# Kernel tuning notes

Hardware: AMD Instinct MI355X
Metric: run time of the kernel (lower is better)

The kernel has to match this reference:

```python
import jax, jax.numpy as jnp
from jax import lax
import numpy as np

D_MODEL = 1024
BATCH = 1
SEQ = 16384
DEPTH = 2
DEC_BATCH = 32
DEC_SEQ = 8
PAST_LEN = 16384

D_CONV = 3 * D_MODEL // 8
CONV_WIDTH = 31
CONV_STATE = CONV_WIDTH - 1
HEAD_DIM = 64
DIL_GROUPS = ((128, 1), (512, 4), (2048, 16))
HEADS_PER_GROUP = 4
N_HEADS = HEADS_PER_GROUP * len(DIL_GROUPS)
D_ATTN = N_HEADS * HEAD_DIM
Q_BLOCK = 128
N_BUCKETS = 32
MAX_DISTANCE = 2048
D_SGU = 3 * D_MODEL // 8
SGU_GROUPS = 4
CHUNK = 128
D_POOL = 3 * D_MODEL // 8
POOL_WINDOWS = (2, 4, 8, 16)
POOL_STATE = max(POOL_WINDOWS) - 1
D_FF = ((8 * D_MODEL // 3 + 255) // 256) * 256
D_PLE = 256
N_BRANCH = 4
SPLITS = (2 * D_CONV,
          2 * D_CONV + D_ATTN,
          2 * D_CONV + 2 * D_ATTN,
          2 * D_CONV + 3 * D_ATTN,
          2 * D_CONV + 3 * D_ATTN + 2 * D_SGU,
          2 * D_CONV + 3 * D_ATTN + 2 * D_SGU + D_POOL)
D_IN = SPLITS[-1] + N_BRANCH * D_MODEL
EPS = 1e-6
NEG_INF = -1e30


def _rmsnorm(x, g):
    xf = x.astype(jnp.float32)
    y = xf * lax.rsqrt(jnp.mean(xf * xf, axis=-1, keepdims=True) + EPS)
    return (y * g.astype(jnp.float32)).astype(x.dtype)


def _layernorm(x, g, b):
    xf = x.astype(jnp.float32)
    mu = jnp.mean(xf, axis=-1, keepdims=True)
    xc = xf - mu
    y = xc * lax.rsqrt(jnp.mean(xc * xc, axis=-1, keepdims=True) + 1e-5)
    return (y * g.astype(jnp.float32) + b.astype(jnp.float32)).astype(x.dtype)


def _t5_bucket(dist):
    max_exact = N_BUCKETS // 2
    d = np.asarray(dist)
    large = max_exact + (np.log(np.maximum(d, 1) / max_exact)
                         / np.log(MAX_DISTANCE / max_exact)
                         * (N_BUCKETS - max_exact)).astype(np.int64)
    large = np.minimum(large, N_BUCKETS - 1)
    return np.where(d < max_exact, d, large).astype(np.int32)


def _dilated_attention(q, k, v, qidx, offsets, bias):
    B, T, H, hd = q.shape
    qb = Q_BLOCK if T % Q_BLOCK == 0 else T
    nb = T // qb
    offs = jnp.asarray(offsets, jnp.int32)
    bias_t = bias.T.astype(jnp.float32)
    scale = HEAD_DIM ** -0.5

    def block(args):
        qblk, qi = args
        idx = qi[:, None] - offs[None, :]
        valid = idx >= 0
        idx = jnp.maximum(idx, 0)
        kg = jnp.take(k, idx, axis=1)
        vg = jnp.take(v, idx, axis=1)
        s = jnp.einsum("bqhd,bqkhd->bqhk", qblk, kg).astype(jnp.float32) * scale + bias_t
        s = jnp.where(valid[None, :, None, :], s, NEG_INF)
        m = jnp.max(s, axis=-1, keepdims=True)
        p = jnp.exp(s - m)
        den = jnp.sum(p, axis=-1, keepdims=True)
        o = jnp.einsum("bqhk,bqkhd->bqhd", p, vg.astype(jnp.float32)) / den
        return o, (m + jnp.log(den))[..., 0]

    qs = q.reshape(B, nb, qb, H, hd).swapaxes(0, 1)
    qis = qidx.reshape(nb, qb)
    o, lse = lax.map(block, (qs, qis))
    return o.swapaxes(0, 1).reshape(B, T, H, hd), lse.swapaxes(0, 1).reshape(B, T, H)


def _layer(x, pe, prev_conv, prev_pool, prev_kv, pos0, lp, rel_bias):
    B, T, _ = x.shape
    dt = x.dtype
    h = _rmsnorm(x, lp["norm_mix"])
    z = h @ lp["w_in"]
    za, zq, zk, zv, zc, zd, zg = jnp.split(z, SPLITS, axis=-1)

    a, b = jnp.split(za, 2, axis=-1)
    glu = a * jax.nn.sigmoid(b)
    ext = jnp.concatenate([prev_conv.astype(dt), glu], axis=1)
    cv = lax.conv_general_dilated(ext, lp["conv_w"][:, None, :].astype(dt), (1,), "VALID",
                                  dimension_numbers=("NWC", "WIO", "NWC"),
                                  feature_group_count=D_CONV) + lp["conv_b"]
    cv = jax.nn.silu(_layernorm(cv, lp["conv_ln_g"], lp["conv_ln_b"]))
    br_a = cv @ lp["w_a_out"]
    new_conv = ext[:, ext.shape[1] - CONV_STATE:]

    q = _rmsnorm(zq.reshape(B, T, N_HEADS, HEAD_DIM), lp["q_norm"])
    k = _rmsnorm(zk.reshape(B, T, N_HEADS, HEAD_DIM), lp["k_norm"])
    v = zv.reshape(B, T, N_HEADS, HEAD_DIM)
    outs, lses, new_kv = [], [], []
    for gi, (win, dil) in enumerate(DIL_GROUPS):
        hs = slice(gi * HEADS_PER_GROUP, (gi + 1) * HEADS_PER_GROUP)
        kv_new = jnp.stack([k[:, :, hs], v[:, :, hs]], axis=2)
        L = prev_kv[gi].shape[1]
        kv_ext = jnp.concatenate([prev_kv[gi].astype(dt), kv_new], axis=1)
        offsets = dil * np.arange(win // dil + 1)
        bias = rel_bias[_t5_bucket(offsets)][:, hs]
        qidx = L + jnp.arange(T, dtype=jnp.int32)
        o, lse = _dilated_attention(q[:, :, hs], kv_ext[:, :, 0], kv_ext[:, :, 1], qidx, offsets, bias)
        outs.append(o)
        lses.append(lse)
        keep = L if L > 0 else min(win, T)
        new_kv.append(kv_ext[:, kv_ext.shape[1] - keep:])
    alpha = jax.nn.softmax(jnp.stack(lses, axis=0), axis=0)
    o = jnp.sum(alpha[..., None] * jnp.stack(outs, axis=0), axis=0)
    br_b = o.reshape(B, T, HEADS_PER_GROUP * HEAD_DIM).astype(dt) @ lp["w_b_out"]

    u, vv = jnp.split(zc, 2, axis=-1)
    vv = _layernorm(vv, lp["sgu_ln_g"], lp["sgu_ln_b"])
    cl = min(T, CHUNK)
    nc = T // cl
    tril = np.tril(np.ones((cl, cl), dtype=bool))
    ws = jnp.where(tril[None], lp["sgu_w"][:, :cl, :cl], 0)
    vr = vv.reshape(B, nc, cl, SGU_GROUPS, D_SGU // SGU_GROUPS)
    sv = jnp.einsum("gij,bcjgd->bcigd", ws, vr) + lp["sgu_b"][:, :cl].T[None, None, :, :, None]
    br_c = (u * sv.reshape(B, T, D_SGU)) @ lp["w_c_out"]

    P = POOL_STATE
    ext_d = jnp.concatenate([prev_pool.astype(dt), zd], axis=1)
    xf = ext_d.astype(jnp.float32)
    S = jnp.concatenate([jnp.zeros((B, 1, D_POOL), jnp.float32), jnp.cumsum(xf, axis=1)], axis=1)
    pos = pos0 + jnp.arange(T)
    cur = xf[:, P:]
    gw = D_POOL // len(POOL_WINDOWS)
    parts = []
    for j, w in enumerate(POOL_WINDOWS):
        cs = slice(j * gw, (j + 1) * gw)
        win_sum = S[:, P + 1:P + 1 + T, cs] - S[:, P + 1 - w:P + 1 - w + T, cs]
        cnt = jnp.minimum(w, pos + 1).astype(jnp.float32)
        parts.append(win_sum / cnt[None, :, None] - cur[:, :, cs])
    pooled = jnp.stack(parts, axis=2).astype(dt)
    mixed = jnp.einsum("btgc,gcd->btgd", pooled, lp["pool_w"]).reshape(B, T, D_POOL) * lp["pool_scale"]
    br_d = mixed @ lp["w_d_out"]
    new_pool = ext_d[:, ext_d.shape[1] - P:]

    gates = jax.nn.sigmoid(zg.reshape(B, T, N_BRANCH, D_MODEL))
    merged = (gates[:, :, 0] * br_a + gates[:, :, 1] * br_b
              + gates[:, :, 2] * br_c + gates[:, :, 3] * br_d)
    x = x + merged @ lp["w_o"]
    h2 = _rmsnorm(x, lp["norm_ffn"])
    x = x + (jax.nn.silu(h2 @ lp["w_gate"]) * (h2 @ lp["w_up"])) @ lp["w_down"]
    x = x + (pe @ lp["w_ple"]) * jax.nn.sigmoid(_rmsnorm(x, lp["ple_norm"]) @ lp["w_ple_gate"])
    return x, new_kv, new_conv, new_pool, vv


def setup_inputs(seed: int = 0) -> dict:
    key = jax.random.key(seed)
    ks = iter(jax.random.split(key, 64))

    def nrm(shape, scale=1.0):
        return scale * jax.random.normal(next(ks), shape, jnp.float32)

    def gain(shape):
        return 1.0 + 0.05 * nrm(shape)

    lens = [min(w, PAST_LEN) for w, _ in DIL_GROUPS]
    return {
        "x_prompt": nrm((BATCH, SEQ, D_MODEL)),
        "x_sample": nrm((DEC_BATCH, DEC_SEQ, D_MODEL)),
        "cache_kv_w128": nrm((DEPTH, DEC_BATCH, lens[0], 2, HEADS_PER_GROUP, HEAD_DIM)),
        "cache_kv_w512": nrm((DEPTH, DEC_BATCH, lens[1], 2, HEADS_PER_GROUP, HEAD_DIM)),
        "cache_kv_w2048": nrm((DEPTH, DEC_BATCH, lens[2], 2, HEADS_PER_GROUP, HEAD_DIM)),
        "state_conv": nrm((DEPTH, DEC_BATCH, CONV_STATE, D_CONV), 0.5),
        "state_pool": nrm((DEPTH, DEC_BATCH, POOL_STATE, D_POOL)),
        "p_prompt": nrm((DEPTH, BATCH, SEQ, D_PLE)),
        "p_sample": nrm((DEPTH, DEC_BATCH, DEC_SEQ, D_PLE)),
        "rel_bias": nrm((N_BUCKETS, N_HEADS), 0.2),
        "norm_mix": gain((DEPTH, D_MODEL)),
        "w_in": nrm((DEPTH, D_MODEL, D_IN), D_MODEL ** -0.5),
        "conv_w": nrm((DEPTH, CONV_WIDTH, D_CONV), CONV_WIDTH ** -0.5),
        "conv_b": nrm((DEPTH, D_CONV), 0.02),
        "conv_ln_g": gain((DEPTH, D_CONV)),
        "conv_ln_b": nrm((DEPTH, D_CONV), 0.02),
        "w_a_out": nrm((DEPTH, D_CONV, D_MODEL), D_CONV ** -0.5),
        "q_norm": gain((DEPTH, HEAD_DIM)),
        "k_norm": gain((DEPTH, HEAD_DIM)),
        "w_b_out": nrm((DEPTH, HEADS_PER_GROUP * HEAD_DIM, D_MODEL), (HEADS_PER_GROUP * HEAD_DIM) ** -0.5),
        "sgu_ln_g": gain((DEPTH, D_SGU)),
        "sgu_ln_b": nrm((DEPTH, D_SGU), 0.02),
        "sgu_w": nrm((DEPTH, SGU_GROUPS, CHUNK, CHUNK), CHUNK ** -0.5),
        "sgu_b": 1.0 + 0.1 * nrm((DEPTH, SGU_GROUPS, CHUNK)),
        "w_c_out": nrm((DEPTH, D_SGU, D_MODEL), D_SGU ** -0.5),
        "pool_w": nrm((DEPTH, len(POOL_WINDOWS), D_POOL // len(POOL_WINDOWS), D_POOL // len(POOL_WINDOWS)),
                      (D_POOL // len(POOL_WINDOWS)) ** -0.5),
        "pool_scale": 1.0 + 0.1 * nrm((DEPTH, D_POOL)),
        "w_d_out": nrm((DEPTH, D_POOL, D_MODEL), D_POOL ** -0.5),
        "w_o": nrm((DEPTH, D_MODEL, D_MODEL), D_MODEL ** -0.5),
        "norm_ffn": gain((DEPTH, D_MODEL)),
        "w_gate": nrm((DEPTH, D_MODEL, D_FF), D_MODEL ** -0.5),
        "w_up": nrm((DEPTH, D_MODEL, D_FF), D_MODEL ** -0.5),
        "w_down": nrm((DEPTH, D_FF, D_MODEL), D_FF ** -0.5),
        "ple_norm": gain((DEPTH, D_MODEL)),
        "w_ple_gate": nrm((DEPTH, D_MODEL, D_MODEL), D_MODEL ** -0.5),
        "w_ple": nrm((DEPTH, D_PLE, D_MODEL), D_PLE ** -0.5),
    }
# ... rest of the reference not shown
```

## Files before the change

### kernel.hip

```cpp
#include <hip/hip_runtime.h>
#include <hip/hip_cooperative_groups.h>
#include <cstdio>
#include <cstdint>
namespace cg = cooperative_groups;

#ifndef MK_ONE_LAUNCH
#define MK_ONE_LAUNCH 1
#endif

#ifndef REP_P0
#define REP_P0 1
#endif
#ifndef DRY_SUB
#define DRY_SUB -1
#endif
#ifndef P0R_T
#define P0R_T 1
#define P0R_X 1
#define P0R_C 1
#endif
#ifndef REP_Z
#define REP_Z 1
#endif
#ifndef REP_POSTZ
// ... 636 lines not shown
        float sq = 0.f, sk = 0.f;
#pragma unroll
        for (int i = 0; i < 8; ++i) { sq += q[i] * q[i]; sk += k[i] * k[i]; }
        sq += __shfl_xor(sq, 1); sq += __shfl_xor(sq, 2); sq += __shfl_xor(sq, 4);
        sk += __shfl_xor(sk, 1); sk += __shfl_xor(sk, 2); sk += __shfl_xor(sk, 4);
        const float rq = rsqrtf(sq * (1.0f / 64.0f) + EPS) * (0.125f * LOG2E), rk = rsqrtf(sk * (1.0f / 64.0f) + EPS);
        const f32x4 qw0 = *(const f32x4*)(qw + dc), qw1 = *(const f32x4*)(qw + dc + 4), kw0 = *(const f32x4*)(kw + dc), kw1 = *(const f32x4*)(kw + dc + 4);
#pragma unroll
        for (int i = 0; i < 4; ++i) { q[i] *= rq * qw0[i]; q[4 + i] *= rq * qw1[i]; k[i] *= rk * kw0[i]; k[4 + i] *= rk * kw1[i]; }
        if (act) {
            *(u32x4*)((bf16_t*)(ws + WS_QN) + (size_t)m * DQ + 8 * ch) = pack8(q);
            *(u32x4*)((bf16_t*)(ws + WS_KN) + (size_t)m * DQ + 8 * ch) = pack8(k);
            const int W = 128 << (2 * g);
            const int pos = isP ? t - (TP - W) : W - 8 + t;
            if (pos >= 0) {
                float* kvp = kv_out_ptr(a->out, g, isP, l, s, pos) + hs * 64 + dc;
                *(f32x4*)kvp = (f32x4){k[0], k[1], k[2], k[3]}; *(f32x4*)(kvp + 4) = (f32x4){k[4], k[5], k[6], k[7]};
                float v[8]; unpack8(*(const u32x4*)(zr + ZV + 8 * ch), v);
                *(f32x4*)(kvp + 256) = (f32x4){v[0], v[1], v[2], v[3]}; *(f32x4*)(kvp + 260) = (f32x4){v[4], v[5], v[6], v[7]};
            }
        }
    }
    {
        float x[8]; const bool act = lane < 48;
        unpack8(Lvv, x);
        float sm = 0.f;
#pragma unroll
        for (int i = 0; i < 8; ++i) sm += x[i];
        sm = wave_sum(act ? sm : 0.f);
        const float mean = sm * (1.0f / 384.0f);
        float sv = 0.f;
#pragma unroll
        for (int i = 0; i < 8; ++i) { x[i] -= mean; sv += x[i] * x[i]; }
        sv = wave_sum(act ? sv : 0.f);
        const float rstd = rsqrtf(sv * (1.0f / 384.0f) + LN_EPS);
        if (act) {
            const float* gg = a->in[IN_SLNG] + l * 384 + 8 * lane; const float* bb = a->in[IN_SLNB] + l * 384 + 8 * lane;
            const f32x4 g0 = *(const f32x4*)gg, g1 = *(const f32x4*)(gg + 4), b0 = *(const f32x4*)bb, b1 = *(const f32x4*)(bb + 4);
#pragma unroll
            for (int i = 0; i < 4; ++i) { x[i] = x[i] * rstd * g0[i] + b0[i]; x[4 + i] = x[4 + i] * rstd * g1[i] + b1[i]; }
            vvpk = pack8(x);
            if (!isP) *(u32x4*)((bf16_t*)(ws + WS_VLN) + (size_t)m * 384 + 8 * lane) = vvpk;
            if (!isP) { float* sp = a->out + O_SGUS + ((size_t)(l * 32 + s) * 8 + t) * 384 + 8 * lane; *(f32x4*)sp = (f32x4){x[0], x[1], x[2], x[3]}; *(f32x4*)(sp + 4) = (f32x4){x[4], x[5], x[6], x[7]}; }
        }
    }
    return vvpk;
}
__device__ __forceinline__ void postz_rows8(ArgsP a, int l, int m0, int lane) {
    u32x4 pk[8];
    PzRow cur = postz_load(a, m0, lane);
#pragma unroll
    for (int r = 0; r < 8; ++r) {
        PzRow nxt = cur;
        if (r < 7) nxt = postz_load(a, m0 + r + 1, lane);
        __builtin_amdgcn_sched_barrier(0);
        pk[r] = postz_row(a, l, m0 + r, lane, cur);
        cur = nxt;
    }
    if (lane < 48) {
        bf16_t* vt = (bf16_t*)(a->ws + WS_VLN) + ((size_t)(m0 >> 7) * 384 + 8 * lane) * 128 + (m0 & 127);
#define PZ_LO(w) ((w) & 0xffffu)
#define PZ_HI(w) ((w) >> 16)
#define PZ_ROW(sel, comp) (u32x4){ sel(pk[0].comp) | (sel(pk[1].comp) << 16), sel(pk[2].comp) | (sel(pk[3].comp) << 16), sel(pk[4].comp) | (sel(pk[5].comp) << 16), sel(pk[6].comp) | (sel(pk[7].comp) << 16) }
        *(u32x4*)(vt + 0 * 128) = PZ_ROW(PZ_LO, x); *(u32x4*)(vt + 1 * 128) = PZ_ROW(PZ_HI, x);
        *(u32x4*)(vt + 2 * 128) = PZ_ROW(PZ_LO, y); *(u32x4*)(vt + 3 * 128) = PZ_ROW(PZ_HI, y);
        *(u32x4*)(vt + 4 * 128) = PZ_ROW(PZ_LO, z); *(u32x4*)(vt + 5 * 128) = PZ_ROW(PZ_HI, z);
        *(u32x4*)(vt + 6 * 128) = PZ_ROW(PZ_LO, w); *(u32x4*)(vt + 7 * 128) = PZ_ROW(PZ_HI, w);
#undef PZ_LO
#undef PZ_HI
#undef PZ_ROW
    }
}

constexpr int TAB_OFF = 122880;
__device__ __forceinline__ void attn_sample_task(ArgsP a, int l, int m, int h, int lane, const LAS float* tab) {
    unsigned char* ws = a->ws;
    const bf16_t* qn = (const bf16_t*)(ws + WS_QN); const bf16_t* kn = (const bf16_t*)(ws + WS_KN); const bf16_t* z = (const bf16_t*)(ws + WS_Z);
    const int g = h >> 2, hs = h & 3, sh = 2 * g, W = 128 << sh;
    const int t = (m - MP) & 7, s = (m - MP) >> 3;
    const int ks = lane >> 3, c = lane & 7;
    float qf[8]; unpack8(*(const u32x4*)(qn + (size_t)m * DQ + h * 64 + 8 * c), qf);
    const float* cache = a->in[IN_C128 + g] + ((size_t)(l * 32 + s) * W) * 512 + hs * 64 + 8 * c;
    const LAS float* tb = tab + h * 132;
    float sc[17];
    const int tk0 = t - (ks << sh);
    const size_t nrow = (size_t)(MP + 8 * s + (tk0 < 0 ? 0 : tk0));
    const int prow0 = tk0 < 0 ? W + tk0 : W - 1;
    {
        float kf[8]; unpack8(*(const u32x4*)(kn + nrow * DQ + h * 64 + 8 * c), kf);
        const float* p = cache + (size_t)prow0 * 512; const f32x4 x0 = *(const f32x4*)p, x1 = *(const f32x4*)(p + 4);
        if (tk0 < 0) { kf[0] = x0[0]; kf[1] = x0[1]; kf[2] = x0[2]; kf[3] = x0[3]; kf[4] = x1[0]; kf[5] = x1[1]; kf[6] = x1[2]; kf[7] = x1[3]; }
        float d = 0.f;
#pragma unroll
        for (int i = 0; i < 8; ++i) d += qf[i] * kf[i];
        d += __shfl_xor(d, 1); d += __shfl_xor(d, 2); d += __shfl_xor(d, 4);
        sc[0] = d + tb[ks];
    }
#pragma unroll
    for (int hb = 0; hb < 2; ++hb) {
        f32x4 x0[8], x1[8];
#pragma unroll
        for (int q = 0; q < 8; ++q) { const int it = 1 + 8 * hb + q; const int j = it * 8 + ks; const int jj = j <= 128 ? j : 128; const float* p = cache + (size_t)(W + t - (jj << sh)) * 512; x0[q] = *(const f32x4*)p; x1[q] = *(const f32x4*)(p + 4); }
        __builtin_amdgcn_sched_barrier(0);
#pragma unroll
        for (int q = 0; q < 8; ++q) {
            const int it = 1 + 8 * hb + q; const int j = it * 8 + ks; const bool inr = j <= 128; const int jj = inr ? j : 128;
            const f32x4 a0 = x0[q], a1 = x1[q];
            float d = (qf[0] * a0[0] + qf[1] * a0[1]) + (qf[2] * a0[2] + qf[3] * a0[3]) + (qf[4] * a1[0] + qf[5] * a1[1]) + (qf[6] * a1[2] + qf[7] * a1[3]);
            d += __shfl_xor(d, 1); d += __shfl_xor(d, 2); d += __shfl_xor(d, 4);
            d += tb[jj];
            sc[it] = inr ? d : -1.0e30f;
        }
        __builtin_amdgcn_sched_barrier(0);
    }
    float mx = sc[0];
#pragma unroll
    for (int it = 1; it < 17; ++it) mx = fmaxf(mx, sc[it]);
    mx = fmaxf(mx, __shfl_xor(mx, 8)); mx = fmaxf(mx, __shfl_xor(mx, 16)); mx = fmaxf(mx, __shfl_xor(mx, 32));
    float sum = 0.f;
#pragma unroll
    for (int it = 0; it < 17; ++it) { sc[it] = __builtin_amdgcn_exp2f(sc[it] - mx); sum += sc[it]; }
    sum += __shfl_xor(sum, 8); sum += __shfl_xor(sum, 16); sum += __shfl_xor(sum, 32);
    float acc[8];
    {
        float vf[8]; unpack8(*(const u32x4*)(z + nrow * ZP + ZV + h * 64 + 8 * c), vf);
        const float* p = cache + (size_t)prow0 * 512 + 256; const f32x4 x0 = *(const f32x4*)p, x1 = *(const f32x4*)(p + 4);
        if (tk0 < 0) { vf[0] = x0[0]; vf[1] = x0[1]; vf[2] = x0[2]; vf[3] = x0[3]; vf[4] = x1[0]; vf[5] = x1[1]; vf[6] = x1[2]; vf[7] = x1[3]; }
#pragma unroll
        for (int i = 0; i < 8; ++i) acc[i] = sc[0] * vf[i];
    }
#pragma unroll
    for (int hb = 0; hb < 2; ++hb) {
        f32x4 x0[8], x1[8];
#pragma unroll
        for (int q = 0; q < 8; ++q) { const int it = 1 + 8 * hb + q; const int j = it * 8 + ks; const int jj = j <= 128 ? j : 128; const float* p = cache + (size_t)(W + t - (jj << sh)) * 512 + 256; x0[q] = *(const f32x4*)p; x1[q] = *(const f32x4*)(p + 4); }
        __builtin_amdgcn_sched_barrier(0);
#pragma unroll
        for (int q = 0; q < 8; ++q) {
            const float pw = sc[1 + 8 * hb + q]; const f32x4 a0 = x0[q], a1 = x1[q];
            acc[0] += pw * a0[0]; acc[1] += pw * a0[1]; acc[2] += pw * a0[2]; acc[3] += pw * a0[3]; acc[4] += pw * a1[0]; acc[5] += pw * a1[1]; acc[6] += pw * a1[2]; acc[7] += pw * a1[3];
        }
        __builtin_amdgcn_sched_barrier(0);
    }
    const float inv = 1.0f / sum;
#pragma unroll
    for (int i = 0; i < 8; ++i) { float v = acc[i]; v += __shfl_xor(v, 8); v += __shfl_xor(v, 16); v += __shfl_xor(v, 32); acc[i] = v * inv; }
    if (lane < 8) *(u32x4*)((bf16_t*)(ws + WS_OPART) + (size_t)m * DQ + h * 64 + 8 * c) = pack8(acc);
    if (lane == 0) ((float*)(ws + WS_LSE))[(size_t)m * 12 + h] = (mx + __builtin_amdgcn_logf(sum) + ATT_C2) * LN2;
}

constexpr int VSP = 72;
typedef short v4i16_t __attribute__((ext_vector_type(4)));
constexpr int NT_ATTP = 12 * (TP / 32);
__device__ __forceinline__ void attn_mfma_task(ArgsP a, LAS unsigned char* wlds, int l, int task, int lane, const LAS float* tab) {
    unsigned char* ws = a->ws;
    const bf16_t* qn = (const bf16_t*)(ws + WS_QN); const bf16_t* kn = (const bf16_t*)(ws + WS_KN); const bf16_t* z = (const bf16_t*)(ws + WS_Z);
    LAS bf16_t* Vs = (LAS bf16_t*)wlds;
    const int h = task / (TP / 32); const int rem = task - h * (TP / 32);
    const int sh = 2 * (h >> 2);
    const int nb = (TP / 32) >> sh;
    const int r = rem / nb, ib = rem - r * nb;
    const int c = lane & 31, hh = lane >> 5;
    const int tq = ((32 * ib + c) << sh) + r;
    bf16x8 qf[4];
#pragma unroll
    for (int s = 0; s < 4; ++s) qf[s] = *(const bf16x8*)(qn + (size_t)tq * DQ + h * 64 + 16 * s + 8 * hh);
    f32x16 o0, o1;
#pragma unroll
    for (int i = 0; i < 16; ++i) { o0[i] = 0.f; o1[i] = 0.f; }
    float lrun = 0.f;
    const int i0 = 32 * ib - 128;
    const LAS float* tb = tab + h * 132;
    bf16x8 kf[4]; u32x4 vr[4];
    {
        int ik = i0 + c; ik = ik < 0 ? 0 : ik; const size_t tk = ((size_t)ik << sh) + r;
#pragma unroll
        for (int s = 0; s < 4; ++s) kf[s] = *(const bf16x8*)(kn + tk * DQ + h * 64 + 16 * s + 8 * hh);
#pragma unroll
        for (int q = 0; q < 4; ++q) { int ikv = i0 + (lane >> 3) + 8 * q; ikv = ikv < 0 ? 0 : ikv; const size_t tv = ((size_t)ikv << sh) + r;
            vr[q] = *(const u32x4*)(z + tv * ZP + ZV + h * 64 + 8 * (lane & 7)); }
    }
#pragma unroll 1
    for (int kt = 0; kt < 5; ++kt) {
        const int ib0 = i0 + 32 * kt;
        bf16x8 kfn[4]; u32x4 vrn[4];
        { const int ibn = i0 + 32 * (kt < 4 ? kt + 1 : 4);
          int ik = ibn + c; ik = ik < 0 ? 0 : ik; const size_t tk = ((size_t)ik << sh) + r;
#pragma unroll
          for (int s = 0; s < 4; ++s) kfn[s] = *(const bf16x8*)(kn + tk * DQ + h * 64 + 16 * s + 8 * hh);
#pragma unroll
          for (int q = 0; q < 4; ++q) { int ikv = ibn + (lane >> 3) + 8 * q; ikv = ikv < 0 ? 0 : ikv; const size_t tv = ((size_t)ikv << sh) + r;
              vrn[q] = *(const u32x4*)(z + tv * ZP + ZV + h * 64 + 8 * (lane & 7)); }
        }
        const bool need_mask = (kt == 0) || (kt == 4) || (ib < 4);
        f32x16 sa;
        if (need_mask) {
#pragma unroll
            for (int reg = 0; reg < 16; ++reg) { const int kr = (reg & 3) + 8 * (reg >> 2) + 4 * hh; const int j = c + 128 - 32 * kt - kr; const int jj = j < 0 ? 0 : (j > 128 ? 128 : j); sa[reg] = tb[jj]; }
        } else {
            const LAS float* tbl = tb + (c + 128 - 32 * kt - 4 * hh);
#pragma unroll
            for (int reg = 0; reg < 16; ++reg) sa[reg] = tbl[-((reg & 3) + 8 * (reg >> 2))];
        }
#pragma unroll
        for (int s = 0; s < 4; ++s) sa = __builtin_amdgcn_mfma_f32_32x32x16_bf16(kf[s], qf[s], sa, 0, 0, 0);
        if (need_mask) {
#pragma unroll
            for (int reg = 0; reg < 16; ++reg) {
                const int kr = (reg & 3) + 8 * (reg >> 2) + 4 * hh;
                const int j = c + 128 - 32 * kt - kr;
                const bool valid = (j >= 0) && (j <= 128) && (ib0 + kr >= 0);
                sa[reg] = valid ? sa[reg] : -1.0e30f;
            }
        }
        float lsum = 0.f;
#pragma unroll
        for (int reg = 0; reg < 16; ++reg) { const float p = __builtin_amdgcn_exp2f(sa[reg]); sa[reg] = p; lsum += p; }
        lrun += lsum;
#pragma unroll
        for (int q = 0; q < 4; ++q) *(LAS u32x4*)(Vs + ((lane >> 3) + 8 * q) * VSP + 8 * (lane & 7)) = vr[q];
#pragma unroll
        for (int s = 0; s < 2; ++s) {
            u32x4 pw; pw.x = cvt_pk_bf16(sa[8 * s + 0], sa[8 * s + 1]); pw.y = cvt_pk_bf16(sa[8 * s + 2], sa[8 * s + 3]); pw.z = cvt_pk_bf16(sa[8 * s + 4], sa[8 * s + 5]); pw.w = cvt_pk_bf16(sa[8 * s + 6], sa[8 * s + 7]);
            const bf16x8 pf = __builtin_bit_cast(bf16x8, pw);
            const LAS bf16_t* vq = Vs + (16 * s + 4 * hh + ((lane & 15) >> 2)) * VSP + 16 * ((lane >> 4) & 1) + 4 * (lane & 3);
            {   const v4i16_t lo = __builtin_amdgcn_ds_read_tr16_b64_v4i16((LAS v4i16_t*)vq), hi = __builtin_amdgcn_ds_read_tr16_b64_v4i16((LAS v4i16_t*)(vq + 8 * VSP));
                const bf16x8 af = {lo[0], lo[1], lo[2], lo[3], hi[0], hi[1], hi[2], hi[3]};
                o0 = __builtin_amdgcn_mfma_f32_32x32x16_bf16(af, pf, o0, 0, 0, 0); }
            {   const v4i16_t lo = __builtin_amdgcn_ds_read_tr16_b64_v4i16((LAS v4i16_t*)(vq + 32)), hi = __builtin_amdgcn_ds_read_tr16_b64_v4i16((LAS v4i16_t*)(vq + 8 * VSP + 32));
                const bf16x8 af = {lo[0], lo[1], lo[2], lo[3], hi[0], hi[1], hi[2], hi[3]};
                o1 = __builtin_amdgcn_mfma_f32_32x32x16_bf16(af, pf, o1, 0, 0, 0); }
        }
#pragma unroll
        for (int s = 0; s < 4; ++s) { kf[s] = kfn[s]; vr[s] = vrn[s]; }
    }
    const float ltot = lrun + __shfl_xor(lrun, 32);
    const float inv = 1.0f / ltot;
    bf16_t* op = (bf16_t*)(ws + WS_OPART) + (size_t)tq * DQ + h * 64 + 4 * hh;
#pragma unroll
    for (int q4 = 0; q4 < 4; ++q4) {
        u32x2 w0; w0.x = cvt_pk_bf16(o0[4 * q4 + 0] * inv, o0[4 * q4 + 1] * inv); w0.y = cvt_pk_bf16(o0[4 * q4 + 2] * inv, o0[4 * q4 + 3] * inv);
        u32x2 w1; w1.x = cvt_pk_bf16(o1[4 * q4 + 0] * inv, o1[4 * q4 + 1] * inv); w1.y = cvt_pk_bf16(o1[4 * q4 + 2] * inv, o1[4 * q4 + 3] * inv);
        *(u32x2*)(op + 8 * q4) = w0; *(u32x2*)(op + 32 + 8 * q4) = w1;
    }
    if (hh == 0) ((float*)(ws + WS_LSE))[(size_t)tq * 12 + h] = (__builtin_amdgcn_logf(ltot) + ATT_C2) * LN2;
}

struct CbRow { float l0, l1, l2; u32x2 w0, w1, w2; };
__device__ __forceinline__ CbRow combine_load(ArgsP a, int m, int lane) {
    unsigned char* ws = a->ws;
    const int hs = lane >> 4, d4 = 4 * (lane & 15);
    const float* ls = (const float*)(ws + WS_LSE) + (size_t)m * 12 + hs;
    const bf16_t* op = (const bf16_t*)(ws + WS_OPART) + (size_t)m * DQ + hs * 64 + d4;
    CbRow R; R.l0 = ls[0]; R.l1 = ls[4]; R.l2 = ls[8]; R.w0 = *(const u32x2*)op; R.w1 = *(const u32x2*)(op + 256); R.w2 = *(const u32x2*)(op + 512);
    return R;
}
__device__ __forceinline__ void combine_row(ArgsP a, int m, int lane, const CbRow& R) {
    unsigned char* ws = a->ws;
    const int hs = lane >> 4, d4 = 4 * (lane & 15);
    const float l0 = R.l0, l1 = R.l1, l2 = R.l2;
    const float mx = fmaxf(l0, fmaxf(l1, l2));
    float e0 = __expf(l0 - mx), e1 = __expf(l1 - mx), e2 = __expf(l2 - mx);
    const float inv = 1.0f / (e0 + e1 + e2); e0 *= inv; e1 *= inv; e2 *= inv;
    const u32x2 w0 = R.w0, w1 = R.w1, w2 = R.w2;
    const float r0 = e0 * bf_lo(w0.x) + e1 * bf_lo(w1.x) + e2 * bf_lo(w2.x), r1 = e0 * bf_hi(w0.x) + e1 * bf_hi(w1.x) + e2 * bf_hi(w2.x);
    const float r2 = e0 * bf_lo(w0.y) + e1 * bf_lo(w1.y) + e2 * bf_lo(w2.y), r3 = e0 * bf_hi(w0.y) + e1 * bf_hi(w1.y) + e2 * bf_hi(w2.y);
    u32x2 o; o.x = cvt_pk_bf16(r0, r1); o.y = cvt_pk_bf16(r2, r3);
    *(u32x2*)((bf16_t*)(ws + WS_ACTB) + (size_t)m * 256 + hs * 64 + d4) = o;
}

constexpr int CT = 32;
template <bool EDGE>
__device__ __forceinline__ void convpool_unit(ArgsP a, LAS unsigned char* lds, int l, int mbase, int s, int t0, int nt, int tid, int lane, int wave) {
    unsigned char* ws = a->ws;
    LAS bf16_t* Gs = (LAS bf16_t*)lds;
    LAS float* CV = (LAS float*)lds;
    LAS bf16_t* Zs = (LAS bf16_t*)(lds + 49152);
    const bf16_t* glub = (const bf16_t*)(ws + WS_GLU) + (size_t)mbase * 384;
    const bf16_t* zd = (const bf16_t*)(ws + WS_Z) + (size_t)mbase * ZP + ZD;
    float w[31]; float cb = 0.f;
    if (tid < 384) {
        const float* cw = a->in[IN_CONVW] + (size_t)l * 31 * 384 + tid;
#pragma unroll
        for (int k = 0; k < 31; ++k) w[k] = cw[k * 384];
        cb = a->in[IN_CONVB][l * 384 + tid];
    }
    __builtin_amdgcn_sched_barrier(0);
    if constexpr (!EDGE) {
        constexpr int NCH = (62 + 47) * 48, NIT = (NCH + 511) / 512;
        u32x4 v[NIT];
#pragma unroll
        for (int k = 0; k < NIT; ++k) {
            int i = tid + 512 * k; i = i < NCH ? i : NCH - 1;
            const bool isg = i < 62 * 48; const int kk = isg ? i : i - 62 * 48; const int r = kk / 48, c8 = kk - r * 48;
            v[k] = isg ? *(const u32x4*)(glub + (size_t)(t0 - 30 + r) * 384 + 8 * c8) : *(const u32x4*)(zd + (size_t)(t0 - 15 + r) * ZP + 8 * c8);
        }
#pragma unroll
        for (int k = 0; k < NIT; ++k) {
            const int i = tid + 512 * k;
            if (i < NCH) { const bool isg = i < 62 * 48; const int kk = isg ? i : i - 62 * 48; const int r = kk / 48, c8 = kk - r * 48; *(LAS u32x4*)((isg ? Gs : Zs) + r * 384 + 8 * c8) = v[k]; }
        }
    } else {
        for (int i = tid; i < (62 + 47) * 48; i += 512) {
            const bool isg = i < 62 * 48; const int k = isg ? i : i - 62 * 48; const int r = k / 48, c8 = k - r * 48;
            const int tt = isg ? t0 - 30 + r : t0 - 15 + r;
            u32x4 v = {0u, 0u, 0u, 0u};
            if (tt >= 0) { if (tt < t0 + nt) v = isg ? *(const u32x4*)(glub + (size_t)tt * 384 + 8 * c8) : *(const u32x4*)(zd + (size_t)tt * ZP + 8 * c8); }
            else if (s >= 0) {
                const float* p = isg ? a->in[IN_SCONV] + ((size_t)(l * 32 + s) * 30 + 30 + tt) * 384 + 8 * c8 : a->in[IN_SPOOL] + ((size_t)(l * 32 + s) * 15 + 15 + tt) * 384 + 8 * c8;
                const f32x4 x0 = *(const f32x4*)p, x1 = *(const f32x4*)(p + 4);
                v.x = cvt_pk_bf16(x0[0], x0[1]); v.y = cvt_pk_bf16(x0[2], x0[3]); v.z = cvt_pk_bf16(x1[0], x1[1]); v.w = cvt_pk_bf16(x1[2], x1[3]);
            }
            *(LAS u32x4*)((isg ? Gs : Zs) + r * 384 + 8 * c8) = v;
        }
    }
    __syncthreads();
    if (tid < 384) {
        const int c = tid;
        float x[CT + 30];
#pragma unroll
        for (int r = 0; r < CT + 30; ++r) x[r] = bf1(Gs[r * 384 + c]);
        asm volatile("s_waitcnt lgkmcnt(0)" ::: "memory");
        __syncthreads();
#pragma unroll
        for (int q = 0; q < CT; ++q) {
            float acc = cb;
#pragma unroll
            for (int k = 0; k < 31; ++k) acc += w[k] * x[q + k];
            CV[q * 384 + c] = acc;
        }
    } else {
        __syncthreads();
        const int c0 = tid - 384;
#pragma unroll 1
        for (int q3 = 0; q3 < 3; ++q3) {
            const int c = c0 + 128 * q3, wg = c / 96;
            float x[CT + 15];
#pragma unroll
            for (int r = 0; r < CT + 15; ++r) x[r] = bf1(Zs[r * 384 + c]);
            float lv[CT + 15], res[CT];
#pragma unroll
            for (int i = 0; i < CT + 15; ++i) lv[i] = x[i];
#pragma unroll
            for (int i = CT + 14; i >= 1; --i) lv[i] += lv[i - 1];
#pragma unroll
            for (int q = 0; q < CT; ++q) res[q] = lv[15 + q];
#pragma unroll
            for (int i = CT + 14; i >= 2; --i) lv[i] += lv[i - 2];
#pragma unroll
            for (int q = 0; q < CT; ++q) res[q] = wg >= 1 ? lv[15 + q] : res[q];
#pragma unroll
            for (int i = CT + 14; i >= 4; --i) lv[i] += lv[i - 4];
#pragma unroll
            for (int q = 0; q < CT; ++q) res[q] = wg >= 2 ? lv[15 + q] : res[q];
#pragma unroll
            for (int i = CT + 14; i >= 8; --i) lv[i] += lv[i - 8];
#pragma unroll
            for (int q = 0; q < CT; ++q) res[q] = wg >= 3 ? lv[15 + q] : res[q];
            const int wlen = 2 << wg;
            bf16_t* op = (bf16_t*)(ws + WS_ACTD) + (size_t)(mbase + t0) * 384 + c;
#pragma unroll
            for (int q = 0; q < CT; ++q) {
                const int cnt = (s < 0) ? min(wlen, t0 + q + 1) : wlen;
                const float pv = res[q] / (float)cnt - x[15 + q];
                if (q < nt) op[(size_t)q * 384] = (bf16_t)(cvt_pk_bf16(pv, 0.f) & 0xffffu);
            }
        }
    }
    float lg[6], lb[6];
    { const float* gp = a->in[IN_CLNG] + l * 384 + lane; const float* bp = a->in[IN_CLNB] + l * 384 + lane;
#pragma unroll
      for (int i = 0; i < 6; ++i) { lg[i] = gp[64 * i]; lb[i] = bp[64 * i]; } }
    __syncthreads();
    for (int tt = wave; tt < nt; tt += 8) {
        float x[6]; float sm = 0.f;
#pragma unroll
        for (int i = 0; i < 6; ++i) { x[i] = CV[tt * 384 + lane + 64 * i]; sm += x[i]; }
        const float mean = wave_sum(sm) * (1.0f / 384.0f);
        float sv = 0.f;
#pragma unroll
        for (int i = 0; i < 6; ++i) { x[i] -= mean; sv += x[i] * x[i]; }
        const float rstd = rsqrtf(wave_sum(sv) * (1.0f / 384.0f) + LN_EPS);
        bf16_t* o = (bf16_t*)(ws + WS_ACTA) + (size_t)(mbase + t0 + tt) * 384;
#pragma unroll
        for (int i = 0; i < 6; ++i) { const int c = lane + 64 * i; const float y = x[i] * rstd * lg[i] + lb[i]; o[c] = (bf16_t)(cvt_pk_bf16(y * sigmoidf_(y), 0.f) & 0xffffu); }
    }
    __syncthreads();
}

__device__ __forceinline__ void sgu_unit(ArgsP a, LAS unsigned char* lds, int l, int m0, int L, int g, int tid) {
    unsigned char* ws = a->ws;
    LAS float* V = (LAS float*)lds;
    LAS float* Wt = (LAS float*)(lds + 128 * 96 * 4);
    const bf16_t* vln = (const bf16_t*)(ws + WS_VLN); const bf16_t* z = (const bf16_t*)(ws + WS_Z);
    for (int i = tid; i < L * 12; i += 512) {
        const int j = i / 12, c8 = i - j * 12; float v[8]; unpack8(*(const u32x4*)(vln + (size_t)(m0 + j) * 384 + g * 96 + 8 * c8), v);
        *(LAS f32x4*)(V + j * 96 + 8 * c8) = (f32x4){v[0], v[1], v[2], v[3]}; *(LAS f32x4*)(V + j * 96 + 8 * c8 + 4) = (f32x4){v[4], v[5], v[6], v[7]};
    }
    const float* sw = a->in[IN_SGUW] + ((size_t)(l * 4 + g) * 128) * 128;
    const int L4 = L / 4;
    for (int i = tid; i < L * L4; i += 512) { const int r = i / L4, j4 = i - r * L4; *(LAS f32x4*)(Wt + r * 128 + 4 * j4) = *(const f32x4*)(sw + (size_t)r * 128 + 4 * j4); }
    __syncthreads();
    if (tid < 384) {
        const int c = tid % 96, iq = tid / 96;
        for (int i = iq; i < L; i += 4) {
            float acc = a->in[IN_SGUB][(l * 4 + g) * 128 + i];
            for (int j = 0; j <= i; ++j) acc += Wt[i * 128 + j] * V[j * 96 + c];
            const float u = bf1(z[(size_t)(m0 + i) * ZP + ZU + g * 96 + c]);
            ((bf16_t*)(ws + WS_ACTC))[(size_t)(m0 + i) * 384 + g * 96 + c] = (bf16_t)(cvt_pk_bf16(u * acc, 0.f) & 0xffffu);
        }
    }
    __syncthreads();
}

template <int IT>
__device__ __forceinline__ void sgu_mfma_tile(ArgsP a, int l, int m0, int g, int ct, int lane) {
    unsigned char* ws = a->ws;
    const int c = lane & 31, hh = lane >> 5;
    const bf16_t* wsb = (const bf16_t*)(ws + WS_SGUW) + ((size_t)(l * 4 + g) * 128 + 32 * IT + c) * 128 + 8 * hh;
    const bf16_t* vp = (const bf16_t*)(ws + WS_VLN) + ((size_t)(m0 >> 7) * 384 + g * 96 + 32 * ct + c) * 128 + 8 * hh;
    f32x16 acc;
#pragma unroll
    for (int i = 0; i < 16; ++i) acc[i] = 0.f;
    constexpr int NST = 2 * (IT + 1);
    bf16x8 afr[NST], bfr[NST];
#pragma unroll
    for (int st = 0; st < NST; ++st) { bfr[st] = *(const bf16x8*)(wsb + 16 * st); afr[st] = *(const bf16x8*)(vp + 16 * st); }
#pragma unroll
    for (int st = 0; st < NST; ++st) acc = __builtin_amdgcn_mfma_f32_32x32x16_bf16(afr[st], bfr[st], acc, 0, 0, 0);
    const int tok = m0 + 32 * IT + c;
    const float bias = a->in[IN_SGUB][(l * 4 + g) * 128 + 32 * IT + c];
    const bf16_t* up = (const bf16_t*)(ws + WS_Z) + (size_t)tok * ZP + ZU + g * 96 + 32 * ct + 4 * hh;
    bf16_t* op = (bf16_t*)(ws + WS_ACTC) + (size_t)tok * 384 + g * 96 + 32 * ct + 4 * hh;
#pragma unroll
    for (int q4 = 0; q4 < 4; ++q4) {
        const u32x2 uw = *(const u32x2*)(up + 8 * q4);
        u32x2 o; o.x = cvt_pk_bf16(bf_lo(uw.x) * (acc[4 * q4 + 0] + bias), bf_hi(uw.x) * (acc[4 * q4 + 1] + bias)); o.y = cvt_pk_bf16(bf_lo(uw.y) * (acc[4 * q4 + 2] + bias), bf_hi(uw.y) * (acc[4 * q4 + 3] + bias));
        *(u32x2*)(op + 8 * q4) = o;
    }
}
__device__ __forceinline__ void sgu_mfma_unit(ArgsP a, int l, int m0, int g, int lane, int wave) {
    if (wave < 3) sgu_mfma_tile<3>(a, l, m0, g, wave, lane);
    else if (wave < 6) { sgu_mfma_tile<2>(a, l, m0, g, wave - 3, lane); sgu_mfma_tile<0>(a, l, m0, g, wave - 3, lane); }
    else if (wave == 6) { sgu_mfma_tile<1>(a, l, m0, g, 0, lane); sgu_mfma_tile<1>(a, l, m0, g, 1, lane); }
    else sgu_mfma_tile<1>(a, l, m0, g, 2, lane);
}

constexpr int NU_ATTP = NT_ATTP / 8;
constexpr int NU_ATTS = MS * 12 / 8;
constexpr int NU_ATT = NU_ATTP + NU_ATTS;
constexpr int NU_SGU = 128 * 4 + 32 * 4;
constexpr int NU_CONV = MP / CT + 32;
constexpr int NU_MIX = NU_ATT + NU_SGU + NU_CONV;
#ifndef MIX_EXTRA_LO
#define MIX_EXTRA_LO 0
#define MIX_EXTRA_HI 0
#endif

__device__ __forceinline__ void p3_mixer(ArgsP a, LAS unsigned char* lds, int l, int tid, int lane, int wave, int G, int bid) {
    LAS float* tab = (LAS float*)(lds + TAB_OFF);
    for (int i = tid; i < 12 * 132; i += 512) { const int h = i / 132, j = i - h * 132; tab[i] = (j <= 128) ? a->in[IN_RELB][(int)T5_BUCKET[h >> 2][j] * 12 + h] * LOG2E - ATT_C2 : 0.f; }
    __syncthreads();
    const int vcu = (G % 8 == 0) ? (bid % 8) * (G / 8) + bid / 8 : bid;
    for (int u = vcu; u < NU_MIX + (MIX_EXTRA_HI - MIX_EXTRA_LO); u += G) {
        int r = u < NU_MIX ? u : MIX_EXTRA_LO + (u - NU_MIX);
        if (r < NU_ATTP) { attn_mfma_task(a, lds + wave * 8192, l, r * 8 + wave, lane, tab); __syncthreads(); continue; } r -= NU_ATTP;
        if (r < NU_ATTS) { const int task = r * 8 + wave; attn_sample_task(a, l, MP + task / 12, task % 12, lane, tab); continue; } r -= NU_ATTS;
        if (r < NU_SGU) { if (r < 512) sgu_mfma_unit(a, l, (r >> 2) * 128, r & 3, lane, wave); else { r -= 512; sgu_unit(a, lds, l, MP + (r >> 2) * 8, 8, r & 3, tid); } continue; } r -= NU_SGU;
        if (r == 0) convpool_unit<true>(a, lds, l, 0, -1, 0, CT, tid, lane, wave); else if (r < MP / CT) convpool_unit<false>(a, lds, l, 0, -1, r * CT, CT, tid, lane, wave); else { r -= MP / CT; convpool_unit<true>(a, lds, l, MP + r * 8, r, 0, 8, tid, lane, wave); }
    }
}


__device__ __forceinline__ void small_gemm_tile(LAS unsigned char* lds, const pg8::Gemm& g, const pg8::Epi& e, int mt, int nt, int tid, int lane, int wave) {
    const int K = g.K, kw = K >> 3, nsteps = kw >> 4;
    const int c = lane & 31, hh = lane >> 5;
    const bf16_t* ap = g.A + (size_t)(MP + 32 * mt + c) * K + wave * kw + 8 * hh;
    const bf16_t* bp = g.Bt + (size_t)(32 * nt + c) * K + wave * kw + 8 * hh;
    f32x16 acc;
#pragma unroll
    for (int i = 0; i < 16; ++i) acc[i] = 0.f;
    for (int s0 = 0; s0 < nsteps; s0 += 8) {
        bf16x8 af[8], bf[8];
#pragma unroll
        for (int i = 0; i < 8; ++i) { const int st = (s0 + i < nsteps) ? s0 + i : nsteps - 1; af[i] = *(const bf16x8*)(ap + 16 * st); bf[i] = *(const bf16x8*)(bp + 16 * st); }
#pragma unroll
        for (int i = 0; i < 8; ++i) { const bf16x8 zz = {0, 0, 0, 0, 0, 0, 0, 0}; const bf16x8 aa = (s0 + i < nsteps) ? af[i] : zz; acc = __builtin_amdgcn_mfma_f32_32x32x16_bf16(bf[i], aa, acc, 0, 0, 0); }
    }
    LAS float* P = (LAS float*)lds;
#pragma unroll
    for (int i = 0; i < 16; ++i) P[(wave * 16 + i) * 64 + lane] = acc[i];
    __syncthreads();
    if (tid < 128) {
        const int m = tid & 31, q4 = tid >> 5;
        f32x4 v0 = {0.f, 0.f, 0.f, 0.f}, v1 = {0.f, 0.f, 0.f, 0.f};
#pragma unroll
        for (int w = 0; w < 8; ++w)
#pragma unroll
            for (int j = 0; j < 4; ++j) { v0[j] += P[(w * 16 + 4 * q4 + j) * 64 + m]; v1[j] += P[(w * 16 + 4 * q4 + j) * 64 + 32 + m]; }
        const int row = MP + 32 * mt + m, col = 32 * nt + 8 * q4;
        const float r = e.needs_rstd() ? e.row_rstd(row) : 1.0f;
        const float ss = e.epi8(row, col, v0, v1, r, e.res_base(row));
        if ((e.mode == pg8::EP_RES || e.mode == pg8::EP_PLE) && e.rs_out) unsafeAtomicAdd(e.rs_out + row, ss);
    }
    __syncthreads();
}

enum { SUB_Z = 0, SUB_POSTZ = 1, SUB_MIX = 2, SUB_COMB = 3, SUB_BR = 4, SUB_WO = 5, SUB_GU = 6, SUB_DN = 7, SUB_PLE = 8, NSUB = 9 };
constexpr int N_PHASES = 1 + 2 * NSUB;
__device__ __forceinline__ int n_passes(int sub) { return sub == SUB_BR ? 4 : (sub == SUB_PLE ? 2 : 1); }
__device__ __forceinline__ void make_pass(ArgsP a, int l, int sub, int p, pg8::Gemm& g, pg8::Epi& e) {
    unsigned char* ws = a->ws; unsigned char* wl = ws + WS_W + (size_t)l * WL;
    float* rs = (float*)(ws + WS_CTL);
    bf16_t* xb = (bf16_t*)(ws + WS_XB); bf16_t* xb2 = (bf16_t*)(ws + WS_XB2); float* xres = (float*)(ws + WS_XRES); bf16_t* z = (bf16_t*)(ws + WS_Z);
    e.mode = 0; e.rowss = nullptr; e.ob = nullptr; e.ldb = 0; e.of = nullptr; e.rin_p = nullptr; e.rin_s = nullptr; e.rin_b = nullptr; e.rs_out = nullptr; e.gate8 = nullptr; e.pl = nullptr; e.mg = nullptr;
    g.M = (sub == SUB_Z || sub == SUB_GU) ? M : MP;
    if (sub == SUB_Z) {
        g.A = xb; g.Bt = (const bf16_t*)(wl + W_IN); g.N = NZ; g.K = D;
        e.mode = pg8::EP_Z; e.rowss = rs + (l == 0 ? RS_MIX0 : RS_MIX1) * RS_STRIDE; e.ob = z; e.ldb = ZP; e.gate8 = ws + WS_ZG8;
    } else if (sub == SUB_BR) {
        g.N = D;
        if (p == 0) { g.A = (const bf16_t*)(ws + WS_ACTA); g.Bt = (const bf16_t*)(wl + W_A); g.K = 384; e.mode = pg8::EP_BR_FIRST; }
        else if (p == 1) { g.A = (const bf16_t*)(ws + WS_ACTB); g.Bt = (const bf16_t*)(wl + W_B); g.K = 256; e.mode = pg8::EP_BR_MID; }
        else if (p == 2) { g.A = (const bf16_t*)(ws + WS_ACTC); g.Bt = (const bf16_t*)(wl + W_C); g.K = 384; e.mode = pg8::EP_BR_MID; }
        else { g.A = (const bf16_t*)(ws + WS_ACTD); g.Bt = (const bf16_t*)(wl + W_D); g.K = 384; e.mode = pg8::EP_BR_LAST; }
        e.gate8 = ws + WS_ZG8 + p * 1024; e.mg = (float*)(ws + WS_MG); e.ob = (bf16_t*)(ws + WS_MGB); e.ldb = D;
    } else if (sub == SUB_WO) {
        g.A = (const bf16_t*)(ws + WS_MGB); g.Bt = (const bf16_t*)(wl + W_O); g.N = D; g.K = D;
        e.mode = pg8::EP_RES; e.ob = xb2; e.ldb = D; e.rs_out = rs + (l == 0 ? RS_FFN0 : RS_FFN1) * RS_STRIDE;
        if (l == 0) { e.rin_p = a->in[IN_XP]; e.rin_s = a->in[IN_XS]; } else e.rin_b = xb;
    } else if (sub == SUB_GU) {
        g.A = xb2; g.Bt = (const bf16_t*)(wl + W_GU); g.N = 2 * DFF; g.K = D;
        e.mode = pg8::EP_GLU; e.rowss = rs + (l == 0 ? RS_FFN0 : RS_FFN1) * RS_STRIDE; e.ob = (bf16_t*)(ws + WS_HFF); e.ldb = DFF;
    } else if (sub == SUB_DN) {
        g.A = (const bf16_t*)(ws + WS_HFF); g.Bt = (const bf16_t*)(wl + W_DN); g.N = D; g.K = DFF;
        e.mode = pg8::EP_RES; e.ob = xb2; e.ldb = D; e.rs_out = rs + (l == 0 ? RS_PLE0 : RS_PLE1) * RS_STRIDE;
        e.rin_b = xb2;
    } else {
        g.N = D;
        if (p == 0) { g.A = (const bf16_t*)(ws + WS_PEB) + (size_t)l * M * DPLE; g.Bt = (const bf16_t*)(wl + W_PLE); g.K = DPLE; e.mode = pg8::EP_PL; e.ob = (bf16_t*)(ws + WS_PL); e.ldb = D; }
        else {
            g.A = xb2; g.Bt = (const bf16_t*)(wl + W_PG); g.K = D;
            e.mode = pg8::EP_PLE; e.rowss = rs + (l == 0 ? RS_PLE0 : RS_PLE1) * RS_STRIDE; e.pl = (const bf16_t*)(ws + WS_PL);
            e.rin_b = xb2;
            if (l == 0) { e.ob = xb; e.ldb = D; e.rs_out = rs + RS_MIX1 * RS_STRIDE; }
            else { e.of = a->out + O_YP; e.ob = nullptr; e.ldb = D; e.rs_out = nullptr; }
        }
    }
}


#ifndef MK_XCD_BARRIER
#define MK_XCD_BARRIER 1
#endif
constexpr int CW_BAR = 131072;
constexpr int LDS_BARST_OFF = LDS_BYTES - 64;
static_assert((CW_BAR + 3456) * 4 <= (int)CTL_ZERO_BYTES, "barrier words inside the memset region");
#define XB_TMO      128
#define XB_XCNT(j)  (256  + 64 * (j))
#define XB_XSUB(j)  (1280 + 64 * (j))
#define XB_XGEN(j)  (2304 + 64 * (j))
#define XB_TOP      3328
#define XB_TOPGEN   3392
#define XCD_BAR_WORDS 3456
#define XB_SPIN_CAP (1u << 18)

__device__ __forceinline__ unsigned xb_ld(unsigned* p)              { return __hip_atomic_load(p, __ATOMIC_RELAXED, __HIP_MEMORY_SCOPE_AGENT); }
__device__ __forceinline__ unsigned xb_add(unsigned* p, unsigned v) { return __hip_atomic_fetch_add(p, v, __ATOMIC_RELAXED, __HIP_MEMORY_SCOPE_AGENT); }
__device__ __forceinline__ unsigned xb_xcc_id() { return (unsigned)__builtin_amdgcn_s_getreg((3 << 11) | 20) & 0xFu; }
#define XB_SPIN(cond, bar) do { unsigned _sp = 0; while (cond) { __builtin_amdgcn_s_sleep(1); \
    if ((++_sp & 255u) == 0u) { if (xb_ld(&(bar)[XB_TMO])) break; if (_sp > XB_SPIN_CAP) { atomicAdd(&(bar)[XB_TMO], 1u); break; } } } } while (0)

struct XcdBarrier {
    unsigned* bar; unsigned x;
    volatile LAS unsigned* st;
};

__device__ __forceinline__ XcdBarrier xcd_barrier_post(unsigned* bar, volatile LAS unsigned* st) {
    XcdBarrier b; b.bar = bar; b.x = xb_xcc_id(); b.st = st;
    if (threadIdx.x == 0) (void)xb_add(&bar[XB_XCNT(b.x)], 1u);
    return b;
}
__device__ __forceinline__ void xcd_barrier_complete(unsigned* bar, unsigned x, unsigned& nloc, unsigned& nx) {
    const unsigned G = gridDim.x * gridDim.y * gridDim.z;
    unsigned sum, cnt, mine, sp = 0u;
    for (;;) {
        sum = 0u; cnt = 0u; mine = 0u;
#pragma unroll
        for (unsigned j = 0; j < 16; ++j) { const unsigned c = xb_ld(&bar[XB_XCNT(j)]); sum += c; cnt += (c > 0u) ? 1u : 0u; mine = (j == x) ? c : mine; }
        if (sum == G) break;
        __builtin_amdgcn_s_sleep(1);
        if ((++sp & 255u) == 0u) { if (xb_ld(&bar[XB_TMO])) break; if (sp > XB_SPIN_CAP) { atomicAdd(&bar[XB_TMO], 1u); break; } }
    }
    nloc = mine > 0u ? mine : 1u; nx = cnt > 0u ? cnt : 1u;
}

__device__ __forceinline__ void xcd_barrier(const XcdBarrier& b) {
    asm volatile("s_waitcnt vmcnt(0)" ::: "memory");
    __syncthreads();
    if (threadIdx.x == 0) {
        unsigned* bar = b.bar;
        __builtin_amdgcn_s_waitcnt(0);
        unsigned nloc = b.st[0], nx = b.st[1];
        if (nloc == 0u) { xcd_barrier_complete(bar, b.x, nloc, nx); b.st[0] = nloc; b.st[1] = nx; }
        const unsigned old = xb_add(&bar[XB_XSUB(b.x)], 1u);
        const unsigned gen = old / nloc;
        if (old + 1u == (gen + 1u) * nloc) {
            __builtin_amdgcn_fence(__ATOMIC_RELEASE, "agent");
            asm volatile("s_waitcnt vmcnt(0)" ::: "memory");
            const unsigned og = xb_add(&bar[XB_TOP], 1u);
            const unsigned tg = og / nx;
            if (og + 1u == (tg + 1u) * nx) xb_add(&bar[XB_TOPGEN], 1u);
            else XB_SPIN(xb_ld(&bar[XB_TOPGEN]) == tg, bar);
            __builtin_amdgcn_fence(__ATOMIC_ACQUIRE, "agent");
            xb_add(&bar[XB_XGEN(b.x)], 1u);
            asm volatile("s_waitcnt vmcnt(0)" ::: "memory");
        } else {
            XB_SPIN(xb_ld(&bar[XB_XGEN(b.x)]) == gen, bar);
            __builtin_amdgcn_fence(__ATOMIC_ACQUIRE, "agent");
// ... 132 lines not shown
```

Measured before the change: 2.107 ms.

## Share K/V tiles in LDS across the 8 waves of a prompt attention unit

Each wave used to load its own sliding 32-key K/V windows straight from global memory, double-buffered in registers. Now the whole block cooperatively loads one shared 384-key window (K in a swizzled layout, V padded) into LDS once per unit. Each wave then reads its five overlapping 32-key tiles from that buffer. This removes redundant global loads of overlapping windows between neighbouring query blocks, at the cost of an extra block barrier and a large LDS footprint that may reduce occupancy.

```diff
diff --git a/kernel.hip b/kernel.hip
--- a/kernel.hip
+++ b/kernel.hip
@@ -812,55 +812,64 @@
 constexpr int VSP = 72;
 typedef short v4i16_t __attribute__((ext_vector_type(4)));
 constexpr int NT_ATTP = 12 * (TP / 32);
-__device__ __forceinline__ void attn_mfma_task(ArgsP a, LAS unsigned char* wlds, int l, int task, int lane, const LAS float* tab) {
+constexpr int AKS_OFF = 0, AVS_OFF = 49152;
+__device__ __forceinline__ void attn_mfma_unit(ArgsP a, LAS unsigned char* lds, int l, int unit, int tid, int lane, int wave, const LAS float* tab) {
     unsigned char* ws = a->ws;
     const bf16_t* qn = (const bf16_t*)(ws + WS_QN); const bf16_t* kn = (const bf16_t*)(ws + WS_KN); const bf16_t* z = (const bf16_t*)(ws + WS_Z);
-    LAS bf16_t* Vs = (LAS bf16_t*)wlds;
-    const int h = task / (TP / 32); const int rem = task - h * (TP / 32);
+    LAS unsigned char* Ks = lds + AKS_OFF;
+    LAS bf16_t* Vs = (LAS bf16_t*)(lds + AVS_OFF);
+    const int task0 = unit * 8;
+    const int h = task0 / (TP / 32); const int rem = task0 - h * (TP / 32);
     const int sh = 2 * (h >> 2);
     const int nb = (TP / 32) >> sh;
-    const int r = rem / nb, ib = rem - r * nb;
+    const int r = rem / nb, ib8 = rem - r * nb;
+    const int ib = ib8 + wave;
     const int c = lane & 31, hh = lane >> 5;
     const int tq = ((32 * ib + c) << sh) + r;
     bf16x8 qf[4];
 #pragma unroll
     for (int s = 0; s < 4; ++s) qf[s] = *(const bf16x8*)(qn + (size_t)tq * DQ + h * 64 + 16 * s + 8 * hh);
+    {
+        const int k0 = 32 * ib8 - 128;
+        int t2 = tid; asm volatile("" : "+v"(t2));
+        const int key0 = t2 >> 3, ch = t2 & 7;
+        const unsigned kcol = (unsigned)(h * 128 + ch * 16), vcol = (unsigned)(ZV * 2 + h * 128 + ch * 16);
+        u32x4 kr[6], vr[6];
+#pragma unroll
+        for (int i = 0; i < 6; ++i) {
+            int ik = k0 + key0 + 64 * i; ik = ik < 0 ? 0 : ik; const unsigned tk = ((unsigned)ik << sh) + r;
+            kr[i] = *(const u32x4*)((const unsigned char*)kn + (tk * (unsigned)(DQ * 2) + kcol));
+            vr[i] = *(const u32x4*)((const unsigned char*)z + (tk * (unsigned)(ZP * 2) + vcol));
+        }
+        __builtin_amdgcn_sched_barrier(0);
+        LAS unsigned char* kw = Ks + key0 * 128 + ((ch ^ (key0 & 7)) << 4);
+        LAS unsigned char* vw = (LAS unsigned char*)Vs + key0 * (VSP * 2) + ch * 16;
+#pragma unroll
+        for (int i = 0; i < 6; ++i) { *(LAS u32x4*)(kw + i * 8192) = kr[i]; *(LAS u32x4*)(vw + i * (64 * VSP * 2)) = vr[i]; }
+    }
     f32x16 o0, o1;
 #pragma unroll
     for (int i = 0; i < 16; ++i) { o0[i] = 0.f; o1[i] = 0.f; }
     float lrun = 0.f;
     const int i0 = 32 * ib - 128;
     const LAS float* tb = tab + h * 132;
-    bf16x8 kf[4]; u32x4 vr[4];
-    {
-        int ik = i0 + c; ik = ik < 0 ? 0 : ik; const size_t tk = ((size_t)ik << sh) + r;
-#pragma unroll
-        for (int s = 0; s < 4; ++s) kf[s] = *(const bf16x8*)(kn + tk * DQ + h * 64 + 16 * s + 8 * hh);
-#pragma unroll
-        for (int q = 0; q < 4; ++q) { int ikv = i0 + (lane >> 3) + 8 * q; ikv = ikv < 0 ? 0 : ikv; const size_t tv = ((size_t)ikv << sh) + r;
-            vr[q] = *(const u32x4*)(z + tv * ZP + ZV + h * 64 + 8 * (lane & 7)); }
-    }
+    __syncthreads();
 #pragma unroll 1
     for (int kt = 0; kt < 5; ++kt) {
         const int ib0 = i0 + 32 * kt;
-        bf16x8 kfn[4]; u32x4 vrn[4];
-        { const int ibn = i0 + 32 * (kt < 4 ? kt + 1 : 4);
-          int ik = ibn + c; ik = ik < 0 ? 0 : ik; const size_t tk = ((size_t)ik << sh) + r;
-#pragma unroll
-          for (int s = 0; s < 4; ++s) kfn[s] = *(const bf16x8*)(kn + tk * DQ + h * 64 + 16 * s + 8 * hh);
-#pragma unroll
-          for (int q = 0; q < 4; ++q) { int ikv = ibn + (lane >> 3) + 8 * q; ikv = ikv < 0 ? 0 : ikv; const size_t tv = ((size_t)ikv << sh) + r;
-              vrn[q] = *(const u32x4*)(z + tv * ZP + ZV + h * 64 + 8 * (lane & 7)); }
-        }
+        const int lk = 32 * (wave + kt);
+        bf16x8 kf[4];
+#pragma unroll
+        for (int s = 0; s < 4; ++s) kf[s] = *(const LAS bf16x8*)(Ks + (lk + c) * 128 + (((2 * s + hh) ^ (c & 7)) << 4));
         const bool need_mask = (kt == 0) || (kt == 4) || (ib < 4);
         f32x16 sa;
         if (need_mask) {
 #pragma unroll
             for (int reg = 0; reg < 16; ++reg) { const int kr = (reg & 3) + 8 * (reg >> 2) + 4 * hh; const int j = c + 128 - 32 * kt - kr; const int jj = j < 0 ? 0 : (j > 128 ? 128 : j); sa[reg] = tb[jj]; }
         } else {
-            const LAS float* tbl = tb + (c + 128 - 32 * kt - 4 * hh);
-#pragma unroll
-            for (int reg = 0; reg < 16; ++reg) sa[reg] = tbl[-((reg & 3) + 8 * (reg >> 2))];
+            const LAS float* tbl = tb + (c + 128 - 27 - 32 * kt - 4 * hh);
+#pragma unroll
+            for (int reg = 0; reg < 16; ++reg) sa[reg] = tbl[27 - ((reg & 3) + 8 * (reg >> 2))];
         }
 #pragma unroll
         for (int s = 0; s < 4; ++s) sa = __builtin_amdgcn_mfma_f32_32x32x16_bf16(kf[s], qf[s], sa, 0, 0, 0);
@@ -878,12 +887,10 @@
         for (int reg = 0; reg < 16; ++reg) { const float p = __builtin_amdgcn_exp2f(sa[reg]); sa[reg] = p; lsum += p; }
         lrun += lsum;
 #pragma unroll
-        for (int q = 0; q < 4; ++q) *(LAS u32x4*)(Vs + ((lane >> 3) + 8 * q) * VSP + 8 * (lane & 7)) = vr[q];
-#pragma unroll
         for (int s = 0; s < 2; ++s) {
             u32x4 pw; pw.x = cvt_pk_bf16(sa[8 * s + 0], sa[8 * s + 1]); pw.y = cvt_pk_bf16(sa[8 * s + 2], sa[8 * s + 3]); pw.z = cvt_pk_bf16(sa[8 * s + 4], sa[8 * s + 5]); pw.w = cvt_pk_bf16(sa[8 * s + 6], sa[8 * s + 7]);
             const bf16x8 pf = __builtin_bit_cast(bf16x8, pw);
-            const LAS bf16_t* vq = Vs + (16 * s + 4 * hh + ((lane & 15) >> 2)) * VSP + 16 * ((lane >> 4) & 1) + 4 * (lane & 3);
+            const LAS bf16_t* vq = Vs + (lk + 16 * s + 4 * hh + ((lane & 15) >> 2)) * VSP + 16 * ((lane >> 4) & 1) + 4 * (lane & 3);
             {   const v4i16_t lo = __builtin_amdgcn_ds_read_tr16_b64_v4i16((LAS v4i16_t*)vq), hi = __builtin_amdgcn_ds_read_tr16_b64_v4i16((LAS v4i16_t*)(vq + 8 * VSP));
                 const bf16x8 af = {lo[0], lo[1], lo[2], lo[3], hi[0], hi[1], hi[2], hi[3]};
                 o0 = __builtin_amdgcn_mfma_f32_32x32x16_bf16(af, pf, o0, 0, 0, 0); }
@@ -891,8 +898,6 @@
                 const bf16x8 af = {lo[0], lo[1], lo[2], lo[3], hi[0], hi[1], hi[2], hi[3]};
                 o1 = __builtin_amdgcn_mfma_f32_32x32x16_bf16(af, pf, o1, 0, 0, 0); }
         }
-#pragma unroll
-        for (int s = 0; s < 4; ++s) { kf[s] = kfn[s]; vr[s] = vrn[s]; }
     }
     const float ltot = lrun + __shfl_xor(lrun, 32);
     const float inv = 1.0f / ltot;
@@ -1124,7 +1129,7 @@
     const int vcu = (G % 8 == 0) ? (bid % 8) * (G / 8) + bid / 8 : bid;
     for (int u = vcu; u < NU_MIX + (MIX_EXTRA_HI - MIX_EXTRA_LO); u += G) {
         int r = u < NU_MIX ? u : MIX_EXTRA_LO + (u - NU_MIX);
-        if (r < NU_ATTP) { attn_mfma_task(a, lds + wave * 8192, l, r * 8 + wave, lane, tab); __syncthreads(); continue; } r -= NU_ATTP;
+        if (r < NU_ATTP) { attn_mfma_unit(a, lds, l, r, tid, lane, wave, tab); __syncthreads(); continue; } r -= NU_ATTP;
         if (r < NU_ATTS) { const int task = r * 8 + wave; attn_sample_task(a, l, MP + task / 12, task % 12, lane, tab); continue; } r -= NU_ATTS;
         if (r < NU_SGU) { if (r < 512) sgu_mfma_unit(a, l, (r >> 2) * 128, r & 3, lane, wave); else { r -= 512; sgu_unit(a, lds, l, MP + (r >> 2) * 8, 8, r & 3, tid); } continue; } r -= NU_SGU;
         if (r == 0) convpool_unit<true>(a, lds, l, 0, -1, 0, CT, tid, lane, wave); else if (r < MP / CT) convpool_unit<false>(a, lds, l, 0, -1, r * CT, CT, tid, lane, wave); else { r -= MP / CT; convpool_unit<true>(a, lds, l, MP + r * 8, r, 0, 8, tid, lane, wave); }
```

New measurement: 2.080 ms. No clear change (-1.3%).
